# Kernel optimization log

Hardware: AMD Instinct MI355X
Metric: run time of the kernel (lower is better)

Reference implementation:

```python
"""Interleaved hybrid diffusion backbone over latent tokens with an un-noised context prefix.

Inputs:
  x      (BATCH, SEQ, D_MODEL)     noisy latent tokens, flattened grid (row = t // GRID_W, col = t % GRID_W)
  c      (BATCH, D_MODEL)          per-sample conditioning vector (timestep + pooled condition)
  ctx    (BATCH, CTX_LEN, D_MODEL) context tokens (no grid, no position)
  c_ctx  (D_MODEL,)                learned constant modulation vector for context tokens
  plus per-layer weights (leading axis = layer or mixer-instance index).
Output:
  latent stream (BATCH, SEQ, D_MODEL) after DEPTH layers.

Layer i uses token mixer (i mod 3): 0 = differential attention, 1 = grouped 2-D Fourier mixing,
2 = multi-scale centred pooling; every layer then applies a squared-ReLU MLP. Each sub-layer is
sandwich-normalised (RMSNorm before and after) with adaLN shift/scale/gate.
"""
import math
import jax, jax.numpy as jnp
from jax import lax

D_MODEL = 2048
BATCH = 4
SEQ = 2048
DEPTH = 4

GRID_W = 64
CTX_LEN = 256
N_MIXERS = 3
N_HEADS = 16
HEAD_DIM = 64
V_HEAD_DIM = 2 * HEAD_DIM
ROPE_BASE = 10000.0
AXIS_ROT = HEAD_DIM // 2
Q_BLOCK = 128
SUBLN_EPS = 1e-5
N_FFT_GROUPS = 4
POOL_WINDOWS = (2, 4, 8, 16)
N_POOL_GROUPS = len(POOL_WINDOWS)
D_FF = 4 * D_MODEL
NORM_EPS = 1e-6
N_MOD = 6
N_A = len(range(0, DEPTH, N_MIXERS))
N_B = len(range(1, DEPTH, N_MIXERS))
N_C = len(range(2, DEPTH, N_MIXERS))


F32 = jnp.float32


def rmsnorm(x, g, eps=NORM_EPS):
    x32 = x.astype(F32)
    y = x32 * lax.rsqrt(jnp.mean(x32 * x32, axis=-1, keepdims=True) + eps)
    return y.astype(x.dtype) * g


def ada_mod(cond, w, b):
    m = jax.nn.silu(cond) @ w + b
    m = m.reshape(m.shape[:-1] + (N_MOD, 1, D_MODEL))
    return [m[..., k, :, :] for k in range(N_MOD)]


def axial_rope_tables(seq_len):
    rows = seq_len // GRID_W
    row = jnp.repeat(jnp.arange(rows), GRID_W).astype(F32)
    col = jnp.tile(jnp.arange(GRID_W), rows).astype(F32)
    n_freq = AXIS_ROT // 2
    inv = 1.0 / (ROPE_BASE ** (jnp.arange(n_freq, dtype=F32) / n_freq))
    ang = jnp.stack([row[:, None] * inv, col[:, None] * inv], axis=1)
    return jnp.cos(ang), jnp.sin(ang)


def apply_axial_rope(x, cos, sin):
    xs = x.reshape(x.shape[:-1] + (2, 2, AXIS_ROT // 2))
    a = xs[..., 0, :]
    b = xs[..., 1, :]
    cs = cos[None, :, None, None].astype(x.dtype)
    sn = sin[None, :, None, None].astype(x.dtype)
    out = jnp.stack([a * cs - b * sn, a * sn + b * cs], axis=-2)
    return out.reshape(x.shape)


def diff_attention(ul, uc, cos, sin, w_qkv, w_o, lq1, lk1, lq2, lk2, g_subln, lambda_init, with_ctx_out):
    B, L, _ = ul.shape

    def proj(u):
        q, k, v = jnp.split(u @ w_qkv, 3, axis=-1)
        sh = u.shape[:2]
        return (q.reshape(sh + (N_HEADS, 2, HEAD_DIM)),
                k.reshape(sh + (N_HEADS, 2, HEAD_DIM)),
                v.reshape(sh + (N_HEADS, V_HEAD_DIM)))

    ql, kl, vl = proj(ul)
    qc, kc, vc = proj(uc)
    ql = apply_axial_rope(ql, cos, sin)
    kl = apply_axial_rope(kl, cos, sin)
    lam = (jnp.exp(jnp.sum(lq1.astype(F32) * lk1.astype(F32)))
           - jnp.exp(jnp.sum(lq2.astype(F32) * lk2.astype(F32))) + lambda_init)
    scale = 1.0 / math.sqrt(HEAD_DIM)

    def attend(q, k, v):
        s = jnp.einsum('bqhcd,bkhcd->bhcqk', q, k).astype(F32) * scale
        p = jax.nn.softmax(s, axis=-1)
        a = (p[:, :, 0] - lam * p[:, :, 1]).astype(v.dtype)
        return jnp.einsum('bhqk,bkhe->bqhe', a, v)

    k_all = jnp.concatenate([kl, kc], axis=1)
    v_all = jnp.concatenate([vl, vc], axis=1)
    nb = L // Q_BLOCK
    qb = ql.reshape(B, nb, Q_BLOCK, N_HEADS, 2, HEAD_DIM).swapaxes(0, 1)
    ol = lax.map(lambda q: attend(q, k_all, v_all), qb)
    ol = ol.swapaxes(0, 1).reshape(B, L, N_HEADS, V_HEAD_DIM)

    def finish(o):
        o = rmsnorm(o, g_subln, SUBLN_EPS) * (1.0 - lambda_init)
        return o.reshape(o.shape[:2] + (N_HEADS * V_HEAD_DIM,)) @ w_o

    yl = finish(ol)
    yc = finish(attend(qc, kc, vc)) if with_ctx_out else None
    return yl, yc


def fourier_mix(u, w_out):
    B, L, D = u.shape
    ug = u.reshape(B, L, N_FFT_GROUPS, D // N_FFT_GROUPS).astype(F32)
    f = jnp.fft.fft2(ug, axes=(1, 3), norm='ortho').real
    return f.astype(u.dtype).reshape(B, L, D) @ w_out


def pool_mix(u, w_pool, pool_scale):
    L = u.shape[1]
    cg = D_MODEL // N_POOL_GROUPS
    t = jnp.arange(L)
    outs = []
    for g, w in enumerate(POOL_WINDOWS):
        ug = u[..., g * cg:(g + 1) * cg]
        cs = jnp.cumsum(ug.astype(F32), axis=1)
        cs = jnp.concatenate([jnp.zeros_like(cs[:, :1]), cs], axis=1)
        lo = jnp.clip(t - w // 2, 0, L)
        hi = jnp.clip(t - w // 2 + w, 0, L)
        cnt = (hi - lo).astype(F32)[None, :, None]
        mean = (jnp.take(cs, hi, axis=1) - jnp.take(cs, lo, axis=1)) / cnt
        outs.append((mean.astype(u.dtype) - ug) @ w_pool[g])
    return jnp.concatenate(outs, axis=-1) * pool_scale


def sq_relu_mlp(u, w1, w2):
    h = jax.nn.relu(u @ w1)
    return (h * h) @ w2


def setup_inputs(seed: int = 0) -> dict:
    key = jax.random.key(seed)
    ks = jax.random.split(key, 24)
    D = D_MODEL
    cg = D // N_POOL_GROUPS
    nrm = lambda k, shape, s: jax.random.normal(k, shape, F32) * s
    return {
        'x': nrm(ks[0], (BATCH, SEQ, D), 1.0),
        'c': nrm(ks[1], (BATCH, D), 1.0),
        'ctx': nrm(ks[2], (BATCH, CTX_LEN, D), 1.0),
        'c_ctx': nrm(ks[3], (D,), 1.0),
        'w_mod': nrm(ks[4], (DEPTH, D, N_MOD * D), 0.5 * D ** -0.5),
        'b_mod': nrm(ks[5], (DEPTH, N_MOD * D), 0.01),
        'g_mix_pre': 1.0 + nrm(ks[6], (DEPTH, D), 0.02),
        'g_mix_post': 1.0 + nrm(ks[7], (DEPTH, D), 0.02),
        'g_mlp_pre': 1.0 + nrm(ks[8], (DEPTH, D), 0.02),
        'g_mlp_post': 1.0 + nrm(ks[9], (DEPTH, D), 0.02),
        'w_qkv': nrm(ks[10], (N_A, D, 3 * D), D ** -0.5),
        'w_attn_out': nrm(ks[11], (N_A, N_HEADS * V_HEAD_DIM, D), (N_HEADS * V_HEAD_DIM) ** -0.5),
        'lambda_q1': nrm(ks[12], (N_A, HEAD_DIM), 0.1),
        'lambda_k1': nrm(ks[13], (N_A, HEAD_DIM), 0.1),
        'lambda_q2': nrm(ks[14], (N_A, HEAD_DIM), 0.1),
        'lambda_k2': nrm(ks[15], (N_A, HEAD_DIM), 0.1),
        'g_subln': 1.0 + nrm(ks[16], (N_A, V_HEAD_DIM), 0.02),
        'w_fourier_out': nrm(ks[17], (N_B, D, D), D ** -0.5),
        'w_pool': nrm(ks[18], (N_C, N_POOL_GROUPS, cg, cg), cg ** -0.5),
        'pool_scale': 1.0 + nrm(ks[19], (N_C, D), 0.1),
        'w_mlp_in': nrm(ks[20], (DEPTH, D, D_FF), D ** -0.5),
        'w_mlp_out': nrm(ks[21], (DEPTH, D_FF, D), D_FF ** -0.5),
    }


def reference(x, c, ctx, c_ctx, w_mod, b_mod, g_mix_pre, g_mix_post, g_mlp_pre, g_mlp_post,
              w_qkv, w_attn_out, lambda_q1, lambda_k1, lambda_q2, lambda_k2, g_subln,
              w_fourier_out, w_pool, pool_scale, w_mlp_in, w_mlp_out):
    xl, xc = x, ctx
    cos, sin = axial_rope_tables(xl.shape[1])
    ia = ib = ic = 0
    for i in range(DEPTH):
        last = i == DEPTH - 1
        kind = i % N_MIXERS
        need_ctx_in = (not last) or kind == 0
        sh1, sc1, gt1, sh2, sc2, gt2 = ada_mod(c, w_mod[i], b_mod[i])
        csh1, csc1, cgt1, csh2, csc2, cgt2 = ada_mod(c_ctx, w_mod[i], b_mod[i])

        ul = rmsnorm(xl, g_mix_pre[i]) * (1.0 + sc1) + sh1
        uc = rmsnorm(xc, g_mix_pre[i]) * (1.0 + csc1) + csh1 if need_ctx_in else None
        if kind == 0:
            lambda_init = 0.8 - 0.6 * math.exp(-0.3 * i)
            yl, yc = diff_attention(ul, uc, cos, sin, w_qkv[ia], w_attn_out[ia],
                                    lambda_q1[ia], lambda_k1[ia], lambda_q2[ia], lambda_k2[ia],
                                    g_subln[ia], lambda_init, not last)
            ia += 1
        elif kind == 1:
            yl = fourier_mix(ul, w_fourier_out[ib])
            yc = None if last else fourier_mix(uc, w_fourier_out[ib])
            ib += 1
        else:
            yl = pool_mix(ul, w_pool[ic], pool_scale[ic])
            yc = None if last else pool_mix(uc, w_pool[ic], pool_scale[ic])
            ic += 1
        xl = xl + gt1 * rmsnorm(yl, g_mix_post[i])

        vl = rmsnorm(xl, g_mlp_pre[i]) * (1.0 + sc2) + sh2
        xl = xl + gt2 * rmsnorm(sq_relu_mlp(vl, w_mlp_in[i], w_mlp_out[i]), g_mlp_post[i])

        if not last:
            xc = xc + cgt1 * rmsnorm(yc, g_mix_post[i])
            vc = rmsnorm(xc, g_mlp_pre[i]) * (1.0 + csc2) + csh2
            xc = xc + cgt2 * rmsnorm(sq_relu_mlp(vc, w_mlp_in[i], w_mlp_out[i]), g_mlp_post[i])
    return xl
```

## Files before the change

kernel.hip:

```cpp
#include <hip/hip_runtime.h>
#include <cstdio>
#include <cstdint>
#include <cmath>

#define PROBE_QKV 1
#define PROBE_FA 1
#define PROBE_FB 1
#define PROBE_MIX 1
#define PROBE_W1 1
#define PROBE_W2 1
#define PROBE_BAR 1
#define PROBE_ATT 1
#define PROBE_PRO 1
#define PROBE_THIN 1
#ifndef MK_MULTI
#define MK_MULTI 0
#endif

#define LAS __attribute__((address_space(3)))
#define GAS __attribute__((address_space(1)))
typedef unsigned short bf16_t;
typedef short bf16x8 __attribute__((ext_vector_type(8)));
typedef short s16x4 __attribute__((ext_vector_type(4)));
typedef float f32x4 __attribute__((ext_vector_type(4)));
// ... 31 lines not shown
constexpr size_t WS_END = 956 * MiB;
constexpr int NSPLIT = 8;

constexpr int RING_BYTES = 131072, LDSCTL_OFF = 139264  , MISC_OFF = LDSCTL_OFF + 320, LDS_BYTES = 147456;

__device__ __forceinline__ unsigned cvt_pk_bf16(float lo, float hi) { unsigned r; asm volatile("v_cvt_pk_bf16_f32 %0, %1, %2" : "=v"(r) : "v"(lo), "v"(hi)); return r; }
__device__ __forceinline__ float bf2f(unsigned short b) { return __uint_as_float(((unsigned)b) << 16); }
__device__ __forceinline__ float wave_sum(float v) {
#pragma unroll
    for (int o = 1; o < 64; o <<= 1) v += __shfl_xor(v, o);
    return v;
}

#define XB_TMO      128
#define XB_XCNT(j)  (256  + 64 * (j))
#define XB_XSUB(j)  (1280 + 64 * (j))
#define XB_XGEN(j)  (2304 + 64 * (j))
#define XB_TOP      3328
#define XB_TOPGEN   3392
#define XCD_BAR_WORDS 3456
#define XB_SPIN_CAP (1u << 18)
constexpr int CW_BAR = 4096;

__device__ __forceinline__ unsigned xb_ld(unsigned* p)              { return __hip_atomic_load(p, __ATOMIC_RELAXED, __HIP_MEMORY_SCOPE_AGENT); }
__device__ __forceinline__ unsigned xb_add(unsigned* p, unsigned v) { return __hip_atomic_fetch_add(p, v, __ATOMIC_RELAXED, __HIP_MEMORY_SCOPE_AGENT); }
__device__ __forceinline__ unsigned xb_xcc_id() { return (unsigned)__builtin_amdgcn_s_getreg((3 << 11) | 20) & 0xFu; }
#define XB_SPIN(cond, bar) do { unsigned _sp = 0; while (cond) { __builtin_amdgcn_s_sleep(1); \
    if ((++_sp & 255u) == 0u) { if (xb_ld(&(bar)[XB_TMO])) break; if (_sp > XB_SPIN_CAP) { atomicAdd(&(bar)[XB_TMO], 1u); break; } } } } while (0)

struct XcdBarrier { unsigned* bar; unsigned x; volatile LAS unsigned* st; };

__device__ __forceinline__ XcdBarrier xcd_barrier_post(unsigned* bar, volatile LAS unsigned* st) {
    XcdBarrier b; b.bar = bar; b.x = xb_xcc_id(); b.st = st;
    if (threadIdx.x == 0) (void)xb_add(&bar[XB_XCNT(b.x)], 1u);
    return b;
}
__device__ __forceinline__ void xcd_barrier_complete(unsigned* bar, unsigned x, unsigned& nloc, unsigned& nx) {
    const unsigned G = gridDim.x * gridDim.y * gridDim.z;
    unsigned sum, cnt, mine, sp = 0u;
    for (;;) {
        sum = 0u; cnt = 0u; mine = 0u;
#pragma unroll
        for (unsigned j = 0; j < 16; ++j) { const unsigned c = xb_ld(&bar[XB_XCNT(j)]); sum += c; cnt += (c > 0u) ? 1u : 0u; mine = (j == x) ? c : mine; }
        if (sum == G) break;
        __builtin_amdgcn_s_sleep(1);
        if ((++sp & 255u) == 0u) { if (xb_ld(&bar[XB_TMO])) break; if (sp > XB_SPIN_CAP) { atomicAdd(&bar[XB_TMO], 1u); break; } }
    }
    nloc = mine > 0u ? mine : 1u; nx = cnt > 0u ? cnt : 1u;
}
__device__ __forceinline__ void xcd_barrier(const XcdBarrier& b) {
    asm volatile("s_waitcnt vmcnt(0)" ::: "memory");
    __syncthreads();
    if (threadIdx.x == 0) {
        unsigned* bar = b.bar;
        __builtin_amdgcn_s_waitcnt(0);
        unsigned nloc = b.st[0], nx = b.st[1];
        if (nloc == 0u) { xcd_barrier_complete(bar, b.x, nloc, nx); b.st[0] = nloc; b.st[1] = nx; }
        const unsigned old = xb_add(&bar[XB_XSUB(b.x)], 1u);
        const unsigned gen = old / nloc;
        if (old + 1u == (gen + 1u) * nloc) {
            __builtin_amdgcn_fence(__ATOMIC_RELEASE, "agent");
            asm volatile("s_waitcnt vmcnt(0)" ::: "memory");
            const unsigned og = xb_add(&bar[XB_TOP], 1u);
            const unsigned tg = og / nx;
            if (og + 1u == (tg + 1u) * nx) xb_add(&bar[XB_TOPGEN], 1u);
            else XB_SPIN(xb_ld(&bar[XB_TOPGEN]) == tg, bar);
            __builtin_amdgcn_fence(__ATOMIC_ACQUIRE, "agent");
// ... 209 lines not shown
                        const float* cs = rope + ((ax ? pcol : prow) * 16 + f0) * 2;
                        const f32x4 cs0 = *(const f32x4*)cs, cs1 = *(const f32x4*)(cs + 4);
                        f32x4 r0, r1;
                        r0[0] = v0[0] * cs0[0] - v0[1] * cs0[1]; r0[1] = v0[0] * cs0[1] + v0[1] * cs0[0];
                        r0[2] = v0[2] * cs0[2] - v0[3] * cs0[3]; r0[3] = v0[2] * cs0[3] + v0[3] * cs0[2];
                        r1[0] = v1[0] * cs1[0] - v1[1] * cs1[1]; r1[1] = v1[0] * cs1[1] + v1[1] * cs1[0];
                        r1[2] = v1[2] * cs1[2] - v1[3] * cs1[3]; r1[3] = v1[2] * cs1[3] + v1[3] * cs1[2];
                        v0 = r0; v1 = r1; }
                    v0 = v0 * sc; v1 = v1 * sc;
                    u32x4 w; w.x = cvt_pk_bf16(v0[0], v0[1]); w.y = cvt_pk_bf16(v0[2], v0[3]); w.z = cvt_pk_bf16(v1[0], v1[1]); w.w = cvt_pk_bf16(v1[2], v1[3]);
                    *(u32x4*)(rowp + bj * HALF) = w; } }
    }
};
}


namespace att {
__device__ __forceinline__ unsigned off_a(unsigned row, unsigned ch) { return 2048u * (row >> 3) + 512u * (ch >> 2) + 64u * (row & 7) + 16u * ((ch & 3) ^ ((row >> 2) & 3)); }
constexpr int KBUF = 0, VBUF = 32768, QOFF = 65536, WSF_OFF = LDSCTL_OFF + 1024;
constexpr float THR = 6.0f;
struct Args { const bf16_t* Q; const bf16_t* K; const bf16_t* V; bf16_t* O; const float* gsub; float lam, post; };
__device__ __forceinline__ s16x4 vtr(const LAS unsigned char* p) { return __builtin_bit_cast(s16x4, __builtin_amdgcn_ds_read_tr16_b64_v4i16((LAS s16x4*)p)); }
__device__ __forceinline__ float half_max(float v) { auto rr = __builtin_amdgcn_permlane32_swap(__float_as_uint(v), __float_as_uint(v), false, false); return fmaxf(__uint_as_float(rr[0]), __uint_as_float(rr[1])); }
__device__ __forceinline__ float half_sum(float v) { auto rr = __builtin_amdgcn_permlane32_swap(__float_as_uint(v), __float_as_uint(v), false, false); return __uint_as_float(rr[0]) + __uint_as_float(rr[1]); }

__device__ __forceinline__ void glds16(const void* gsrc, unsigned lds_dst) { unsigned keep;
    asm volatile("s_mov_b32 %0, m0\n\ts_mov_b32 m0, %2\n\ts_nop 0\n\tglobal_load_lds_dwordx4 %1, off\n\ts_mov_b32 m0, %0" : "=&s"(keep) : "v"(gsrc), "s"(lds_dst) : "memory"); }
__device__ __forceinline__ float max3f(float a, float b, float c) { float r; asm("v_max3_f32 %0, %1, %2, %3" : "=v"(r) : "v"(a), "v"(b), "v"(c)); return r; }
__device__ __forceinline__ float max2f(float a, float b) { float r; asm("v_max_f32_e32 %0, %1, %2" : "=v"(r) : "v"(a), "v"(b)); return r; }
__device__ __forceinline__ float fsub_s(float a, float b) { float r; asm("v_sub_f32_e32 %0, %1, %2" : "=v"(r) : "v"(a), "v"(b)); return r; }
__device__ __forceinline__ float fadd_s(float a, float b) { float r; asm("v_add_f32_e32 %0, %1, %2" : "=v"(r) : "v"(a), "v"(b)); return r; }
typedef __bf16 bf16x2_t __attribute__((ext_vector_type(2)));
__device__ __forceinline__ unsigned cvtpk_b(float lo, float hi) { const f32x2 v = {lo, hi}; const bf16x2_t b = __builtin_convertvector(v, bf16x2_t); return __builtin_bit_cast(unsigned, b); }
__device__ __forceinline__ void unit(LAS unsigned char* lds, const Args& P, int b, int h, int q0, int nlat, int tid) {
    const int lane = tid & 63, r32 = lane & 31, hi = lane >> 5; const int wid = __builtin_amdgcn_readfirstlane(tid >> 6);
    const int nt = nlat + 4;
    LAS unsigned char* Qs = lds + QOFF + wid * 8192;
    LAS float* wsf = (LAS float*)(lds + WSF_OFF + wid * 256);
    {   const bf16_t* qrow = P.Q + (size_t)(q0 + wid * 32 + r32) * D + h * 128 + hi * 8;
#pragma unroll
        for (int c = 0; c < 2; ++c)
#pragma unroll
            for (int d0 = 0; d0 < 4; ++d0) { const u32x4 v = *(const u32x4*)(qrow + c * 64 + d0 * 16); *(LAS u32x4*)(Qs + ((c * 4 + d0) * 2 + hi) * 512 + r32 * 16) = v; } }
    unsigned goff[2];
#pragma unroll
    for (int i = 0; i < 2; ++i) { const unsigned p = 2 * wid + i, rg = p >> 1, chq = (p & 1) * 2 + (lane >> 5), r7 = (lane >> 2) & 7, x = lane & 3, rsw = (r7 >> 2) | ((rg & 1) << 1);
        goff[i] = ((8 * rg + r7) * D + h * 128 + (4 * chq + (x ^ rsw)) * 8) * 2; }
#define ATT_GROW(t) ((t) < nlat ? b * SEQ + 64 * (t) : ML + b * CL + 64 * ((t) - nlat))
#define ATT_DMA(t, buf) do { const size_t g_ = (size_t)ATT_GROW(t) * D * 2; _Pragma("unroll") for (int i_ = 0; i_ < 2; ++i_) { \
        glds16((const char*)P.K + g_ + goff[i_], (unsigned)__builtin_amdgcn_readfirstlane(lds0 + KBUF + (buf) * 16384 + (2 * wid + i_) * 1024)); \
        glds16((const char*)P.V + g_ + goff[i_], (unsigned)__builtin_amdgcn_readfirstlane(lds0 + VBUF + (buf) * 16384 + (2 * wid + i_) * 1024)); } } while (0)
    const unsigned lds0 = (unsigned)(uintptr_t)lds;
    ATT_DMA(0, 0);
    unsigned kb[2];
#pragma unroll
    for (int e = 0; e < 2; ++e) kb[e] = 2048u * (r32 >> 3) + 64u * (r32 & 7) + 16u * ((unsigned)(2 * e + hi) ^ ((r32 >> 2) & 3));
    const unsigned blk = (lane >> 4) & 1, q_ = (lane & 15) >> 2, p_ = lane & 3;
    unsigned vb[2];
#pragma unroll
    for (int t = 0; t < 2; ++t) vb[t] = 2048u * t + 64u * (4 * hi + q_) + 16u * ((2 * blk + (p_ >> 1)) ^ ((2 * t + hi) & 3)) + 8u * (p_ & 1);
    float m0 = -1e30f, m1 = -1e30f, l0 = 0.f, l1 = 0.f;
    f32x16 o[2][4];
#pragma unroll
    for (int c = 0; c < 2; ++c)
#pragma unroll
        for (int d = 0; d < 4; ++d) o[c][d] = f32x16{};
    asm volatile("s_waitcnt vmcnt(0)" ::: "memory");
    __syncthreads();
#define SB() __builtin_amdgcn_sched_barrier(0)
#define ATT_SMB(S0, S1, i, M, SUM, PW) do { const float a_ = (i) < 8 ? S0[2 * ((i) & 7)] : S1[2 * ((i) & 7)], b_ = (i) < 8 ? S0[2 * ((i) & 7) + 1] : S1[2 * ((i) & 7) + 1]; \
        const float ea_ = __builtin_amdgcn_exp2f(fsub_s(a_, M)), eb_ = __builtin_amdgcn_exp2f(fsub_s(b_, M)); SUM += ea_; SUM += eb_; PW[i] = cvtpk_b(ea_, eb_); asm volatile("" : "+v"(SUM), "+v"(PW[i])); } while (0)
#define ATT_SMA(S0, S1, c, MC, LC) do { asm volatile("s_nop 15\n\ts_nop 7" : "+v"(S0), "+v"(S1)); \
        float a_ = max3f(S0[0], S0[1], S1[0]), b_ = max3f(S0[2], S0[3], S1[1]); a_ = max3f(a_, S1[2], S1[3]); \
        _Pragma("unroll") for (int r_ = 4; r_ < 16; r_ += 4) { a_ = max3f(a_, S0[r_], S0[r_ + 1]); b_ = max3f(b_, S0[r_ + 2], S0[r_ + 3]); a_ = max3f(a_, S1[r_], S1[r_ + 1]); b_ = max3f(b_, S1[r_ + 2], S1[r_ + 3]); } \
        const float mx_ = half_max(max2f(a_, b_)); \
        if (__any(mx_ - MC > THR)) { const float mn_ = fmaxf(MC, mx_), al_ = __builtin_amdgcn_exp2f(MC - mn_); MC = mn_; LC *= al_; if (hi == 0) wsf[r32] = al_; \
            _Pragma("unroll") for (int g4 = 0; g4 < 4; ++g4) { const f32x4 a4 = *(const LAS f32x4*)(wsf + 8 * g4 + 4 * hi); \
                _Pragma("unroll") for (int d = 0; d < 4; ++d) { o[c][d][4 * g4 + 0] *= a4[0]; o[c][d][4 * g4 + 1] *= a4[1]; o[c][d][4 * g4 + 2] *= a4[2]; o[c][d][4 * g4 + 3] *= a4[3]; } } } } while (0)
#define ATT_LDQK(c, d0, QF, K0, K1) do { QF = *(const LAS bf16x8*)(Qs + (((c) * 4 + (d0)) * 2 + hi) * 512 + r32 * 16); \
        K0 = *(const LAS bf16x8*)(Kb + kb[(d0) & 1] + 512 * (2 * (c) + ((d0) >> 1))); K1 = *(const LAS bf16x8*)(Kb + kb[(d0) & 1] + 512 * (2 * (c) + ((d0) >> 1)) + 8192); } while (0)
#define ATT_LDV(i, LO, HH) do { LO = vtr(Vb + vb[0] + 4096 * ((i) >> 2) + 512 * ((i) & 3)); HH = vtr(Vb + vb[1] + 4096 * ((i) >> 2) + 512 * ((i) & 3)); } while (0)
#define ATT_VF(LO, HH) ((bf16x8){LO[0], LO[1], LO[2], LO[3], HH[0], HH[1], HH[2], HH[3]})
#define ATT_PA(PW, ks) ((bf16x8)__builtin_bit_cast(bf16x8, (u32x4){PW[4 * (ks)], PW[4 * (ks) + 1], PW[4 * (ks) + 2], PW[4 * (ks) + 3]}))
#pragma unroll 1
    for (int t = 0; t < nt; ++t) {
        const int buf = t & 1;
        if (t + 1 < nt) ATT_DMA(t + 1, buf ^ 1);
        const LAS unsigned char* Kb = lds + KBUF + buf * 16384; const LAS unsigned char* Vb = lds + VBUF + buf * 16384;
        unsigned pw0[16], pw1[16];
        f32x16 sa = f32x16{}, sb = f32x16{};
        SB();
        {   bf16x8 qfA, k0A, k1A, qfB, k0B, k1B;
            ATT_LDQK(0, 0, qfA, k0A, k1A); ATT_LDQK(0, 1, qfB, k0B, k1B); SB();
            sa = __builtin_amdgcn_mfma_f32_32x32x16_bf16(k0A, qfA, sa, 0, 0, 0); sb = __builtin_amdgcn_mfma_f32_32x32x16_bf16(k1A, qfA, sb, 0, 0, 0); SB();
            ATT_LDQK(0, 2, qfA, k0A, k1A); SB();
            sa = __builtin_amdgcn_mfma_f32_32x32x16_bf16(k0B, qfB, sa, 0, 0, 0); sb = __builtin_amdgcn_mfma_f32_32x32x16_bf16(k1B, qfB, sb, 0, 0, 0); SB();
            ATT_LDQK(0, 3, qfB, k0B, k1B); SB();
            sa = __builtin_amdgcn_mfma_f32_32x32x16_bf16(k0A, qfA, sa, 0, 0, 0); sb = __builtin_amdgcn_mfma_f32_32x32x16_bf16(k1A, qfA, sb, 0, 0, 0); SB();
            sa = __builtin_amdgcn_mfma_f32_32x32x16_bf16(k0B, qfB, sa, 0, 0, 0); sb = __builtin_amdgcn_mfma_f32_32x32x16_bf16(k1B, qfB, sb, 0, 0, 0); }
        SB();
        ATT_SMA(sa, sb, 0, m0, l0);
        SB();
        f32x16 ta = f32x16{}, tb = f32x16{};
        {   bf16x8 qf, k0, k1; float sum = 0.f;
            ATT_LDQK(1, 0, qf, k0, k1); SB();
#define ATT_C(d0) do { ta = __builtin_amdgcn_mfma_f32_32x32x16_bf16(k0, qf, ta, 0, 0, 0); SB(); \
            if ((d0) < 3) k0 = *(const LAS bf16x8*)(Kb + kb[((d0) + 1) & 1] + 512 * (2 + (((d0) + 1) >> 1))); \
            ATT_SMB(sa, sb, 4 * (d0) + 0, m0, sum, pw0); ATT_SMB(sa, sb, 4 * (d0) + 1, m0, sum, pw0); SB(); \
            tb = __builtin_amdgcn_mfma_f32_32x32x16_bf16(k1, qf, tb, 0, 0, 0); SB(); \
            if ((d0) < 3) { qf = *(const LAS bf16x8*)(Qs + ((4 + (d0) + 1) * 2 + hi) * 512 + r32 * 16); k1 = *(const LAS bf16x8*)(Kb + kb[((d0) + 1) & 1] + 512 * (2 + (((d0) + 1) >> 1)) + 8192); } \
            ATT_SMB(sa, sb, 4 * (d0) + 2, m0, sum, pw0); ATT_SMB(sa, sb, 4 * (d0) + 3, m0, sum, pw0); SB(); } while (0)
            ATT_C(0); ATT_C(1); ATT_C(2); ATT_C(3);
#undef ATT_C
            l0 += sum; }
        ATT_SMA(ta, tb, 1, m1, l1);
        SB();
        {   s16x4 loA, hhA, loB, hhB, loC, hhC; float sum = 0.f;
            ATT_LDV(0, loA, hhA); ATT_LDV(1, loB, hhB); SB();
#define ATT_E(i, LOc, HHc, LOn, HHn) do { if ((i) + 2 < 16) ATT_LDV((i) + 2, LOn, HHn); SB(); \
            o[0][(i) & 3] = __builtin_amdgcn_mfma_f32_32x32x16_bf16(ATT_PA(pw0, (i) >> 2), ATT_VF(LOc, HHc), o[0][(i) & 3], 0, 0, 0); SB(); ATT_SMB(ta, tb, i, m1, sum, pw1); SB(); } while (0)
            ATT_E(0, loA, hhA, loC, hhC); ATT_E(1, loB, hhB, loA, hhA); ATT_E(2, loC, hhC, loB, hhB);
            ATT_E(3, loA, hhA, loC, hhC); ATT_E(4, loB, hhB, loA, hhA); ATT_E(5, loC, hhC, loB, hhB);
            ATT_E(6, loA, hhA, loC, hhC); ATT_E(7, loB, hhB, loA, hhA); ATT_E(8, loC, hhC, loB, hhB);
            ATT_E(9, loA, hhA, loC, hhC); ATT_E(10, loB, hhB, loA, hhA); ATT_E(11, loC, hhC, loB, hhB);
            ATT_E(12, loA, hhA, loC, hhC); ATT_E(13, loB, hhB, loA, hhA); ATT_E(14, loC, hhC, loB, hhB);
            ATT_E(15, loA, hhA, loC, hhC);
#undef ATT_E
            l1 += sum; }
#pragma unroll
        for (int ks = 0; ks < 4; ++ks) {
            s16x4 lo[4], hh[4];
#pragma unroll
            for (int d = 0; d < 4; ++d) ATT_LDV(4 * ks + d, lo[d], hh[d]);
#pragma unroll
            for (int d = 0; d < 4; ++d) o[1][d] = __builtin_amdgcn_mfma_f32_32x32x16_bf16(ATT_PA(pw1, ks), ATT_VF(lo[d], hh[d]), o[1][d], 0, 0, 0);
            SB();
        }
        asm volatile("s_waitcnt vmcnt(0)" ::: "memory");
        __syncthreads();
    }
#undef ATT_SMB
#undef ATT_SMA
#undef ATT_LDQK
#undef ATT_LDV
#undef ATT_VF
#undef ATT_PA
#undef SB
#undef ATT_GROW
#undef ATT_DMA
    l0 = half_sum(l0); l1 = half_sum(l1);
    if (hi == 0) { wsf[r32] = 1.0f / l0; wsf[32 + r32] = P.lam / l1; }
    float ss[16];
#pragma unroll
    for (int r = 0; r < 16; ++r) ss[r] = 0.f;
#pragma unroll
    for (int g4 = 0; g4 < 4; ++g4) { const f32x4 a4 = *(const LAS f32x4*)(wsf + 8 * g4 + 4 * hi), b4 = *(const LAS f32x4*)(wsf + 32 + 8 * g4 + 4 * hi);
#pragma unroll
        for (int d = 0; d < 4; ++d)
#pragma unroll
            for (int e = 0; e < 4; ++e) { const float v = o[0][d][4 * g4 + e] * a4[e] - o[1][d][4 * g4 + e] * b4[e]; o[0][d][4 * g4 + e] = v; ss[4 * g4 + e] += v * v; } }
#pragma unroll
    for (int r = 0; r < 16; ++r) {
        float v = ss[r];
#pragma unroll
        for (int s = 1; s < 32; s <<= 1) v += __shfl_xor(v, s);
        ss[r] = (1.0f / sqrtf(v * (1.0f / 128.0f) + SUBLN_EPS)) * P.post;
    }
    bf16_t* Ow = P.O + (size_t)(q0 + wid * 32) * D + h * 128 + r32;
#pragma unroll
    for (int d = 0; d < 4; ++d) { const float gs = P.gsub[32 * d + r32];
#pragma unroll
        for (int r = 0; r < 16; ++r) { const int row = (r & 3) + 8 * (r >> 2) + 4 * hi; const float v = o[0][d][r] * ss[r] * gs;
            Ow[(size_t)row * D + 32 * d] = (bf16_t)(cvt_pk_bf16(v, 0.f) & 0xffffu); } }
    __syncthreads();
}
}

struct ThinArgs {
    const float* xin_lat; const float* xin_ctx;
    const bf16_t* y;
    float* xout_lat; float* xout_ctx;
    const float* g_post; const float* gate;
    bf16_t* uout;
    const float* g_pre; const float* sc; const float* sh;
    const float* yc; int nslab;
    int nrows;
};
__device__ __forceinline__ void thin_phase(const ThinArgs& T, int gw, int ngw, int lane) {
#pragma unroll 1
    for (int row = gw; row < T.nrows; row += ngw) {
        const int mrow = row < ML ? (row >> 11) : 4;
        const float* xr = row < ML ? T.xin_lat + (size_t)row * D : T.xin_ctx + (size_t)(row - ML) * D;
        f32x4 xv[8];
#pragma unroll
        for (int j = 0; j < 8; ++j) xv[j] = *(const f32x4*)(xr + 256 * j + 4 * lane);
        if (T.y) {
            f32x4 yv[8]; float s = 0.f;
            if (row >= ML && T.nslab > 0) {
                const float* yr = T.yc + (size_t)(row - ML) * D;
#pragma unroll
                for (int j = 0; j < 8; ++j) yv[j] = *(const f32x4*)(yr + 256 * j + 4 * lane);
#pragma unroll 1
                for (int sl = 1; sl < T.nslab; ++sl) { yr += (size_t)MC * D;
#pragma unroll
                    for (int j = 0; j < 8; ++j) yv[j] = yv[j] + *(const f32x4*)(yr + 256 * j + 4 * lane); }
            } else {
                const bf16_t* yr = T.y + (size_t)row * D;
// ... 165 lines not shown
#else
#define GRID_BAR() xcd_barrier(bar)
#endif
#define PH_BEGIN(k) if ((k) >= P.ph_lo && (k) < P.ph_hi) {
#define PH_END(k)   if ((k) + 1 < P.ph_hi) { GRID_BAR(); for (int rb_ = 1; rb_ < PROBE_BAR; ++rb_) GRID_BAR(); } }
#define WSP(T, off) ((T*)(P.ws + (off)))

template <int L, int PH0>
__device__ __forceinline__ void layer(const Params& P, const Ctx& C, const XcdBarrier& bar) {
    constexpr int kind = L % 3; constexpr bool lastl = (L == 3);
    constexpr int Mact = lastl ? ML : MT;
    constexpr int NMIX = (kind == 2) ? 1 : 2;
    LAS unsigned char* lds = C.lds;
    if constexpr (kind == 0) {
        constexpr int ia = L / 3;
        PH_BEGIN(PH0)
        { pg8::Sched S{}; S.A = (const char*)WSP(bf16_t, WS_U); S.B = (const char*)(WSP(bf16_t, WS_WQKV) + (size_t)ia * 3 * D * D); S.lda = D * 2; S.ldb = D * 2; S.nt = D / 64;
          S.nM = MT / 256; S.nN = 3 * D / 256; S.ngroups = 1; S.a_g = 0; S.b_g = 0; S.G = C.G; S.c = C.bx;
          pg8::EpiQKV E{WSP(bf16_t, WS_Q), WSP(const float, WS_ROPE)};
          _Pragma("unroll") for (int rep_ = 0; rep_ < PROBE_QKV; ++rep_) { int tid_ = C.tid; if (rep_) { __builtin_amdgcn_sched_barrier(0); __syncthreads(); asm volatile("" : "+v"(tid_)); __builtin_amdgcn_sched_barrier(0); } pg8::gemm_phase(lds, S, E, tid_); } }
        PH_END(PH0)
        PH_BEGIN(PH0 + 1)
        { const float* lq1 = P.in[12] + ia * 64; const float* lk1 = P.in[13] + ia * 64; const float* lq2 = P.in[14] + ia * 64; const float* lk2 = P.in[15] + ia * 64;
          const float d1 = wave_sum(lq1[C.lane] * lk1[C.lane]), d2 = wave_sum(lq2[C.lane] * lk2[C.lane]);
          const float li = (L == 0) ? P.lam_init0 : P.lam_init3;
          att::Args A{WSP(bf16_t, WS_Q), WSP(bf16_t, WS_K), WSP(bf16_t, WS_V), WSP(bf16_t, WS_O), P.in[16] + ia * 128, expf(d1) - expf(d2) + li, 1.0f - li};
          _Pragma("unroll 1") for (int rep_ = 0; rep_ < PROBE_ATT; ++rep_) {
          constexpr int nlat_units = NB * NH * (SEQ / 256);
          const int per = (nlat_units + C.G - 1) / C.G;
#pragma unroll 1
          for (int i = 0; i < per; ++i) {
              if constexpr (false) { if (i == (C.vcu & 1)) { int tid_ = C.tid; asm volatile("" : "+v"(tid_));
                  prologue<1>(P, lds, tid_, __builtin_amdgcn_readfirstlane(tid_ >> 6), tid_ & 63, C.vcu, C.G); __syncthreads(); } }
              const int uu = C.vcu * per + i; if (uu < nlat_units) { const int bh = uu >> 3, qb = uu & 7; { int tid_ = C.tid; asm volatile("" : "+v"(tid_)); att::unit(lds, A, bh >> 4, bh & 15, (bh >> 4) * SEQ + qb * 256, SEQ / 64, tid_); } } }
          if constexpr (!lastl) { for (int uc = C.bx; uc < NB * NH; uc += C.G) { const int b = uc >> 4, h = uc & 15; { int tid_ = C.tid; asm volatile("" : "+v"(tid_)); att::unit(lds, A, b, h, ML + b * CL, 0, tid_); } } } } }
        PH_END(PH0 + 1)
    } else if constexpr (kind == 1) {
        PH_BEGIN(PH0)
        { pg8::Sched S{}; S.A = (const char*)WSP(bf16_t, WS_T1); S.B = (const char*)WSP(bf16_t, WS_U); S.lda = 512 * 2; S.ldb = D * 2; S.nt = 8; S.nM = 4; S.nN = Mact / 256; S.ngroups = 4; S.a_g = 0; S.b_g = 512 * 2; S.G = C.G; S.c = C.bx;
          pg8::EpiFA E{WSP(bf16_t, WS_YT), WSP(bf16_t, WS_YTC)};
          _Pragma("unroll") for (int rep_ = 0; rep_ < PROBE_FA; ++rep_) { int tid_ = C.tid; if (rep_) { __builtin_amdgcn_sched_barrier(0); __syncthreads(); asm volatile("" : "+v"(tid_)); __builtin_amdgcn_sched_barrier(0); } pg8::gemm_phase(lds, S, E, tid_); } }
        PH_END(PH0)
        PH_BEGIN(PH0 + 1)
        { pg8::Sched S{}; S.A = (const char*)WSP(bf16_t, WS_A2); S.B = (const char*)WSP(bf16_t, WS_YT); S.lda = 4096 * 2; S.ldb = 16384 * 2; S.nt = 64; S.nM = 8; S.nN = 8; S.ngroups = 4; S.a_g = 0; S.b_g = 4096 * 2; S.G = C.G; S.c = C.bx;
          pg8::EpiBf16<0> E{WSP(bf16_t, WS_O), (unsigned)D, SEQ};
          _Pragma("unroll") for (int rep_ = 0; rep_ < PROBE_FB; ++rep_) { int tid_ = C.tid; if (rep_) { __builtin_amdgcn_sched_barrier(0); __syncthreads(); asm volatile("" : "+v"(tid_)); __builtin_amdgcn_sched_barrier(0); } pg8::gemm_phase(lds, S, E, tid_); }
          if constexpr (!lastl) { pg8::Sched S2{}; S2.A = (const char*)WSP(bf16_t, WS_A2C); S2.B = (const char*)WSP(bf16_t, WS_YTC); S2.lda = 512 * 2; S2.ldb = 2048 * 2; S2.nt = 8; S2.nM = 1; S2.nN = 8; S2.ngroups = 4; S2.a_g = 0; S2.b_g = 512 * 2; S2.G = C.G; S2.c = C.bx;
            pg8::EpiBf16<0> E2{WSP(bf16_t, WS_O) + (size_t)ML * D, (unsigned)D, CL};
            _Pragma("unroll") for (int rep_ = 0; rep_ < PROBE_FB; ++rep_) { int tid_ = C.tid; if (rep_) { __builtin_amdgcn_sched_barrier(0); __syncthreads(); asm volatile("" : "+v"(tid_)); __builtin_amdgcn_sched_barrier(0); } pg8::gemm_phase(lds, S2, E2, tid_); } } }
        PH_END(PH0 + 1)
    } else {
        PH_BEGIN(PH0) for (int rep_ = 0; rep_ < PROBE_THIN; ++rep_) pool_phase(WSP(bf16_t, WS_U), WSP(bf16_t, WS_O), Mact, C.gw, C.NGW, C.lane); PH_END(PH0)
    }
    PH_BEGIN(PH0 + NMIX)
    { pg8::Sched S{}; S.A = (const char*)WSP(bf16_t, WS_O); S.lda = D * 2; S.G = C.G; S.c = C.bx;
      if constexpr (kind == 2) { S.B = (const char*)WSP(bf16_t, WS_WPOOL); S.ldb = 512 * 2; S.nt = 8; S.nM = Mact / 256; S.nN = 2; S.ngroups = 4; S.a_g = 512 * 2; S.b_g = 512 * 512 * 2;
          pg8::EpiY E{WSP(bf16_t, WS_Y), (unsigned)D, P.in[19], 512}; _Pragma("unroll") for (int rep_ = 0; rep_ < PROBE_MIX; ++rep_) { int tid_ = C.tid; if (rep_) { __builtin_amdgcn_sched_barrier(0); __syncthreads(); asm volatile("" : "+v"(tid_)); __builtin_amdgcn_sched_barrier(0); } pg8::gemm_phase(lds, S, E, tid_); } }
      else { S.B = kind == 0 ? (const char*)(WSP(bf16_t, WS_WO) + (size_t)(L / 3) * D * D) : (const char*)WSP(bf16_t, WS_WF); S.ldb = D * 2; S.nt = D / 64; S.nM = ML / 256; S.nN = D / 256; S.ngroups = 1;
          pg8::EpiY E{WSP(bf16_t, WS_Y), (unsigned)D, nullptr, 0}; _Pragma("unroll") for (int rep_ = 0; rep_ < PROBE_MIX; ++rep_) { int tid_ = C.tid; if (rep_) { __builtin_amdgcn_sched_barrier(0); __syncthreads(); asm volatile("" : "+v"(tid_)); __builtin_amdgcn_sched_barrier(0); } pg8::gemm_phase(lds, S, E, tid_); }
          if constexpr (!lastl) { pg8::Sched S2 = S; S2.A = (const char*)(WSP(bf16_t, WS_O) + (size_t)ML * D); S2.nt = D / 64 / NSPLIT; S2.nM = MC / 256; S2.ngroups = NSPLIT; S2.a_g = (D / NSPLIT) * 2; S2.b_g = (D / NSPLIT) * 2;
              pg8::EpiF32 E2{WSP(float, WS_YC), (unsigned)D, nullptr, 0, (size_t)MC * D}; _Pragma("unroll") for (int rep_ = 0; rep_ < PROBE_MIX; ++rep_) { int tid_ = C.tid; if (rep_) { __builtin_amdgcn_sched_barrier(0); __syncthreads(); asm volatile("" : "+v"(tid_)); __builtin_amdgcn_sched_barrier(0); } pg8::gemm_phase(lds, S2, E2, tid_); } } } }
    PH_END(PH0 + NMIX)
    PH_BEGIN(PH0 + NMIX + 1)
    { const float* modl = WSP(const float, WS_MOD) + (size_t)L * 5 * MODROW; float* X = WSP(float, WS_X);
      ThinArgs T{}; T.xin_lat = L == 0 ? P.in[0] : X; T.xin_ctx = L == 0 ? P.in[2] : X + (size_t)ML * D; T.y = WSP(const bf16_t, WS_Y); T.xout_lat = X; T.xout_ctx = X + (size_t)ML * D;
      T.yc = WSP(const float, WS_YC); T.nslab = (kind == 2 || lastl) ? 0 : NSPLIT;
      T.g_post = P.in[7] + L * D; T.gate = modl + 2 * D; T.uout = WSP(bf16_t, WS_U); T.g_pre = P.in[8] + L * D; T.sc = modl + 4 * D; T.sh = modl + 3 * D; T.nrows = Mact;
      thin_phase(T, C.gw, C.NGW, C.lane);
// ... 5 lines not shown
    PH_END(PH0 + NMIX + 2)
    PH_BEGIN(PH0 + NMIX + 3)
    { pg8::Sched S{}; S.A = (const char*)WSP(bf16_t, WS_H); S.B = (const char*)(WSP(bf16_t, WS_W2) + (size_t)L * D * FF); S.lda = FF * 2; S.ldb = FF * 2; S.nt = FF / 64; S.nM = ML / 256; S.nN = D / 256; S.ngroups = 1; S.G = C.G; S.c = C.bx;
      pg8::EpiY E{WSP(bf16_t, WS_Y), (unsigned)D, nullptr, 0}; _Pragma("unroll") for (int rep_ = 0; rep_ < PROBE_W2; ++rep_) { int tid_ = C.tid; if (rep_) { __builtin_amdgcn_sched_barrier(0); __syncthreads(); asm volatile("" : "+v"(tid_)); __builtin_amdgcn_sched_barrier(0); } pg8::gemm_phase(lds, S, E, tid_); }
      if constexpr (!lastl) { pg8::Sched S2 = S; S2.A = (const char*)(WSP(bf16_t, WS_H) + (size_t)ML * FF); S2.nt = FF / 64 / NSPLIT; S2.nM = MC / 256; S2.ngroups = NSPLIT; S2.a_g = (FF / NSPLIT) * 2; S2.b_g = (FF / NSPLIT) * 2;
          pg8::EpiF32 E2{WSP(float, WS_YC), (unsigned)D, nullptr, 0, (size_t)MC * D}; _Pragma("unroll") for (int rep_ = 0; rep_ < PROBE_W2; ++rep_) { int tid_ = C.tid; if (rep_) { __builtin_amdgcn_sched_barrier(0); __syncthreads(); asm volatile("" : "+v"(tid_)); __builtin_amdgcn_sched_barrier(0); } pg8::gemm_phase(lds, S2, E2, tid_); } } }
    PH_END(PH0 + NMIX + 3)
    PH_BEGIN(PH0 + NMIX + 4)
    { const float* modl = WSP(const float, WS_MOD) + (size_t)L * 5 * MODROW; float* X = WSP(float, WS_X);
      ThinArgs T{}; T.xin_lat = X; T.xin_ctx = X + (size_t)ML * D; T.y = WSP(const bf16_t, WS_Y); T.xout_lat = lastl ? P.out : X; T.xout_ctx = X + (size_t)ML * D;
      T.yc = WSP(const float, WS_YC); T.nslab = lastl ? 0 : NSPLIT;
      T.g_post = P.in[9] + L * D; T.gate = modl + 5 * D; T.nrows = Mact;
      if constexpr (!lastl) { const float* modn = modl + 5 * MODROW; T.uout = WSP(bf16_t, WS_U); T.g_pre = P.in[6] + (L + 1) * D; T.sc = modn + 1 * D; T.sh = modn + 0 * D; }
      thin_phase(T, C.gw, C.NGW, C.lane);
      for (int rep_ = 1; rep_ < PROBE_THIN; ++rep_) { ThinArgs T2 = T; if (T2.xout_lat) { T2.xout_lat = WSP(float, WS_END); T2.xout_ctx = WSP(float, WS_END) + (size_t)ML * D; } if (T2.uout) T2.uout = WSP(bf16_t, WS_END + 80 * MiB); thin_phase(T2, C.gw, C.NGW, C.lane); } }
    PH_END(PH0 + NMIX + 4)
}
constexpr int PH_L0 = 2, PH_L1 = PH_L0 + 7, PH_L2 = PH_L1 + 7, PH_L3 = PH_L2 + 6, N_PHASES = PH_L3 + 7;

__global__ void __launch_bounds__(NTHR, 2) fwd_kernel(Params P) {
    extern __shared__ __attribute__((aligned(16))) unsigned char lds_raw[];
    Ctx C; C.lds = (LAS unsigned char*)lds_raw;
    C.tid = threadIdx.x; C.lane = C.tid & 63; C.wave = __builtin_amdgcn_readfirstlane(C.tid >> 6);
    C.G = gridDim.x; C.bx = blockIdx.x; C.vcu = (C.G % 8 == 0) ? (C.bx % 8) * (C.G / 8) + C.bx / 8 : C.bx;
    C.gw = C.vcu * NWAVES + C.wave; C.NGW = C.G * NWAVES;
    for (int u = C.tid; u < (LDS_BYTES - LDSCTL_OFF) / 4; u += NTHR) ((LAS unsigned*)(C.lds + LDSCTL_OFF))[u] = 0u;
    __syncthreads();
#if MK_MULTI
    XcdBarrier bar{};
#else
    XcdBarrier bar = xcd_barrier_post(WSP(unsigned, WS_CTL) + CW_BAR, (volatile LAS unsigned*)(C.lds + MISC_OFF) + 8);
#endif
    PH_BEGIN(0) for (int rep_ = 0; rep_ < PROBE_PRO; ++rep_) { prologue<2>(P, C.lds, C.tid, C.wave, C.lane, C.vcu, C.G); __syncthreads(); } PH_END(0)
    PH_BEGIN(1)
    { const float* mod = WSP(const float, WS_MOD);
      ThinArgs T{}; T.xin_lat = P.in[0]; T.xin_ctx = P.in[2]; T.y = nullptr; T.uout = WSP(bf16_t, WS_U); T.g_pre = P.in[6]; T.sc = mod + 1 * D; T.sh = mod + 0 * D; T.nrows = MT;
      thin_phase(T, C.gw, C.NGW, C.lane);
      for (int rep_ = 1; rep_ < PROBE_THIN; ++rep_) { ThinArgs T2 = T; if (T2.xout_lat) { T2.xout_lat = WSP(float, WS_END); T2.xout_ctx = WSP(float, WS_END) + (size_t)ML * D; } if (T2.uout) T2.uout = WSP(bf16_t, WS_END + 80 * MiB); thin_phase(T2, C.gw, C.NGW, C.lane); } }
    PH_END(1)
    layer<0, PH_L0>(P, C, bar);
    layer<1, PH_L1>(P, C, bar);
    layer<2, PH_L2>(P, C, bar);
    layer<3, PH_L3>(P, C, bar);
}
#undef PH_BEGIN
#undef PH_END
#undef GRID_BAR

extern "C" void kernel_launch(void* const* d_in, const int* in_sizes, int n_in, void* d_out, int out_size, void* d_ws, size_t ws_size, hipStream_t stream) {
    static int grid = 0;
    if (grid == 0) {
        if (n_in != 22 || out_size != ML * D || ws_size < WS_END + 128 * MiB) { fprintf(stderr, "kernel_launch: unexpected problem: n_in %d out %d ws %zu (need %zu)\n", n_in, out_size, ws_size, (size_t)WS_END); grid = -1; return; }
        int dev = 0, cus = 0, per_cu = 0;
        if (hipGetDevice(&dev) != hipSuccess || hipDeviceGetAttribute(&cus, hipDeviceAttributeMultiprocessorCount, dev) != hipSuccess) { grid = -1; return; }
        if (hipFuncSetAttribute((const void*)fwd_kernel, hipFuncAttributeMaxDynamicSharedMemorySize, LDS_BYTES) != hipSuccess) { fprintf(stderr, "kernel_launch: hipFuncSetAttribute failed\n"); grid = -1; return; }
        if (hipOccupancyMaxActiveBlocksPerMultiprocessor(&per_cu, (const void*)fwd_kernel, NTHR, LDS_BYTES) != hipSuccess || per_cu < 1) fprintf(stderr, "kernel_launch: occupancy query says %d\n", per_cu);
        (void)hipGetLastError();
        grid = cus;
    }
    if (grid < 0) return;
    (void)in_sizes;
    hipMemsetAsync((char*)d_ws + WS_CTL, 0, CTL_BYTES, stream);
    Params p{};
    for (int i = 0; i < 22; ++i) p.in[i] = (const float*)d_in[i];
    p.out = (float*)d_out; p.ws = (unsigned char*)d_ws;
    p.lam_init0 = (float)(0.8 - 0.6 * exp(-0.3 * 0.0)); p.lam_init3 = (float)(0.8 - 0.6 * exp(-0.3 * 3.0));
// ... 10 lines not shown
```

Before: 4.200 ms.

## Skip softmax max tracking with checked fallback; remap blocks by actual XCD placement

The attention unit becomes a template. By default it runs a fast path that takes exp2 of the raw scores, with no running row-max and no rescaling. If any row sum falls outside a safe float range, the workgroup sets an LDS flag and recomputes the unit with the original max-subtracted softmax. Separately, each block records its arrival index on its XCD and, when the per-XCD counts match an even 8-way split, block ids are remapped so that work units are grouped by the XCD they actually run on. The cost is an extra check and sync per unit, plus a full recompute whenever the fast path fails.

Result: no change. 4.136 ms (-1.5%).

```diff
diff --git a/kernel.hip b/kernel.hip
--- a/kernel.hip
+++ b/kernel.hip
@@ -87,7 +87,7 @@
 
 __device__ __forceinline__ XcdBarrier xcd_barrier_post(unsigned* bar, volatile LAS unsigned* st) {
     XcdBarrier b; b.bar = bar; b.x = xb_xcc_id(); b.st = st;
-    if (threadIdx.x == 0) (void)xb_add(&bar[XB_XCNT(b.x)], 1u);
+    if (threadIdx.x == 0) st[2] = xb_add(&bar[XB_XCNT(b.x)], 1u);
     return b;
 }
 __device__ __forceinline__ void xcd_barrier_complete(unsigned* bar, unsigned x, unsigned& nloc, unsigned& nx) {
@@ -363,7 +363,8 @@
 __device__ __forceinline__ float fadd_s(float a, float b) { float r; asm("v_add_f32_e32 %0, %1, %2" : "=v"(r) : "v"(a), "v"(b)); return r; }
 typedef __bf16 bf16x2_t __attribute__((ext_vector_type(2)));
 __device__ __forceinline__ unsigned cvtpk_b(float lo, float hi) { const f32x2 v = {lo, hi}; const bf16x2_t b = __builtin_convertvector(v, bf16x2_t); return __builtin_bit_cast(unsigned, b); }
-__device__ __forceinline__ void unit(LAS unsigned char* lds, const Args& P, int b, int h, int q0, int nlat, int tid) {
+template <bool SAFE>
+__device__ __forceinline__ bool unit(LAS unsigned char* lds, const Args& P, int b, int h, int q0, int nlat, int tid) {
     const int lane = tid & 63, r32 = lane & 31, hi = lane >> 5; const int wid = __builtin_amdgcn_readfirstlane(tid >> 6);
     const int nt = nlat + 4;
     LAS unsigned char* Qs = lds + QOFF + wid * 8192;
@@ -400,7 +401,8 @@
     __syncthreads();
 #define SB() __builtin_amdgcn_sched_barrier(0)
 #define ATT_SMB(S0, S1, i, M, SUM, PW) do { const float a_ = (i) < 8 ? S0[2 * ((i) & 7)] : S1[2 * ((i) & 7)], b_ = (i) < 8 ? S0[2 * ((i) & 7) + 1] : S1[2 * ((i) & 7) + 1]; \
-        const float ea_ = __builtin_amdgcn_exp2f(fsub_s(a_, M)), eb_ = __builtin_amdgcn_exp2f(fsub_s(b_, M)); SUM += ea_; SUM += eb_; PW[i] = cvtpk_b(ea_, eb_); asm volatile("" : "+v"(SUM), "+v"(PW[i])); } while (0)
+        const float ea_ = SAFE ? __builtin_amdgcn_exp2f(fsub_s(a_, M)) : __builtin_amdgcn_exp2f(a_), eb_ = SAFE ? __builtin_amdgcn_exp2f(fsub_s(b_, M)) : __builtin_amdgcn_exp2f(b_); \
+        SUM += ea_; SUM += eb_; PW[i] = cvtpk_b(ea_, eb_); asm volatile("" : "+v"(SUM), "+v"(PW[i])); } while (0)
 #define ATT_SMA(S0, S1, c, MC, LC) do { asm volatile("s_nop 15\n\ts_nop 7" : "+v"(S0), "+v"(S1)); \
         float a_ = max3f(S0[0], S0[1], S1[0]), b_ = max3f(S0[2], S0[3], S1[1]); a_ = max3f(a_, S1[2], S1[3]); \
         _Pragma("unroll") for (int r_ = 4; r_ < 16; r_ += 4) { a_ = max3f(a_, S0[r_], S0[r_ + 1]); b_ = max3f(b_, S0[r_ + 2], S0[r_ + 3]); a_ = max3f(a_, S1[r_], S1[r_ + 1]); b_ = max3f(b_, S1[r_ + 2], S1[r_ + 3]); } \
@@ -430,7 +432,7 @@
             sa = __builtin_amdgcn_mfma_f32_32x32x16_bf16(k0A, qfA, sa, 0, 0, 0); sb = __builtin_amdgcn_mfma_f32_32x32x16_bf16(k1A, qfA, sb, 0, 0, 0); SB();
             sa = __builtin_amdgcn_mfma_f32_32x32x16_bf16(k0B, qfB, sa, 0, 0, 0); sb = __builtin_amdgcn_mfma_f32_32x32x16_bf16(k1B, qfB, sb, 0, 0, 0); }
         SB();
-        ATT_SMA(sa, sb, 0, m0, l0);
+        if constexpr (SAFE) ATT_SMA(sa, sb, 0, m0, l0);
         SB();
         f32x16 ta = f32x16{}, tb = f32x16{};
         {   bf16x8 qf, k0, k1; float sum = 0.f;
@@ -444,7 +446,7 @@
             ATT_C(0); ATT_C(1); ATT_C(2); ATT_C(3);
 #undef ATT_C
             l0 += sum; }
-        ATT_SMA(ta, tb, 1, m1, l1);
+        if constexpr (SAFE) ATT_SMA(ta, tb, 1, m1, l1);
         SB();
         {   s16x4 loA, hhA, loB, hhB, loC, hhC; float sum = 0.f;
             ATT_LDV(0, loA, hhA); ATT_LDV(1, loB, hhB); SB();
@@ -480,6 +482,7 @@
 #undef ATT_GROW
 #undef ATT_DMA
     l0 = half_sum(l0); l1 = half_sum(l1);
+    const bool ok = SAFE || !__any(!(l0 > 7.9e-31f && l0 < 1.26e30f && l1 > 7.9e-31f && l1 < 1.26e30f));
     if (hi == 0) { wsf[r32] = 1.0f / l0; wsf[32 + r32] = P.lam / l1; }
     float ss[16];
 #pragma unroll
@@ -504,6 +507,16 @@
         for (int r = 0; r < 16; ++r) { const int row = (r & 3) + 8 * (r >> 2) + 4 * hi; const float v = o[0][d][r] * ss[r] * gs;
             Ow[(size_t)row * D + 32 * d] = (bf16_t)(cvt_pk_bf16(v, 0.f) & 0xffffu); } }
     __syncthreads();
+    return ok;
+}
+__device__ __forceinline__ void unit_checked(LAS unsigned char* lds, const Args& P, int b, int h, int q0, int nlat, int tid) {
+    volatile LAS unsigned* flag = (volatile LAS unsigned*)(lds + MISC_OFF) + 16;
+    const bool ok = unit<false>(lds, P, b, h, q0, nlat, tid);
+    if (!ok && (tid & 63) == 0) *flag = 1u;
+    __syncthreads();
+    const unsigned f = *flag;
+    __syncthreads();
+    if (f) { if (tid == 0) *flag = 0u; (void)unit<true>(lds, P, b, h, q0, nlat, tid); }
 }
 }
 
@@ -735,8 +748,8 @@
           for (int i = 0; i < per; ++i) {
               if constexpr (false) { if (i == (C.vcu & 1)) { int tid_ = C.tid; asm volatile("" : "+v"(tid_));
                   prologue<1>(P, lds, tid_, __builtin_amdgcn_readfirstlane(tid_ >> 6), tid_ & 63, C.vcu, C.G); __syncthreads(); } }
-              const int uu = C.vcu * per + i; if (uu < nlat_units) { const int bh = uu >> 3, qb = uu & 7; { int tid_ = C.tid; asm volatile("" : "+v"(tid_)); att::unit(lds, A, bh >> 4, bh & 15, (bh >> 4) * SEQ + qb * 256, SEQ / 64, tid_); } } }
-          if constexpr (!lastl) { for (int uc = C.bx; uc < NB * NH; uc += C.G) { const int b = uc >> 4, h = uc & 15; { int tid_ = C.tid; asm volatile("" : "+v"(tid_)); att::unit(lds, A, b, h, ML + b * CL, 0, tid_); } } } } }
+              const int uu = C.vcu * per + i; if (uu < nlat_units) { const int bh = uu >> 3, qb = uu & 7; { int tid_ = C.tid; asm volatile("" : "+v"(tid_)); att::unit_checked(lds, A, bh >> 4, bh & 15, (bh >> 4) * SEQ + qb * 256, SEQ / 64, tid_); } } }
+          if constexpr (!lastl) { for (int uc = C.bx; uc < NB * NH; uc += C.G) { const int b = uc >> 4, h = uc & 15; { int tid_ = C.tid; asm volatile("" : "+v"(tid_)); att::unit_checked(lds, A, b, h, ML + b * CL, 0, tid_); } } } } }
         PH_END(PH0 + 1)
     } else if constexpr (kind == 1) {
         PH_BEGIN(PH0)
@@ -808,6 +821,16 @@
     XcdBarrier bar = xcd_barrier_post(WSP(unsigned, WS_CTL) + CW_BAR, (volatile LAS unsigned*)(C.lds + MISC_OFF) + 8);
 #endif
     PH_BEGIN(0) for (int rep_ = 0; rep_ < PROBE_PRO; ++rep_) { prologue<2>(P, C.lds, C.tid, C.wave, C.lane, C.vcu, C.G); __syncthreads(); } PH_END(0)
+#if !MK_MULTI
+    if (P.ph_lo == 0 && P.ph_hi > 1) {
+        volatile LAS unsigned* st = (volatile LAS unsigned*)(C.lds + MISC_OFF) + 8;
+        if (C.tid == 0) { unsigned* bw = WSP(unsigned, WS_CTL) + CW_BAR; bool okc = (C.G % 8 == 0);
+            for (unsigned j = 0; j < 16; ++j) { const unsigned cnt = xb_ld(&bw[XB_XCNT(j)]); okc = okc && (cnt == (j < 8 ? (unsigned)C.G / 8u : 0u)); }
+            st[3] = okc ? st[2] * 8u + bar.x : (unsigned)blockIdx.x; }
+        __syncthreads();
+        C.bx = (int)st[3]; C.vcu = (C.G % 8 == 0) ? (C.bx % 8) * (C.G / 8) + C.bx / 8 : C.bx; C.gw = C.vcu * NWAVES + C.wave;
+    }
+#endif
     PH_BEGIN(1)
     { const float* mod = WSP(const float, WS_MOD);
       ThinArgs T{}; T.xin_lat = P.in[0]; T.xin_ctx = P.in[2]; T.y = nullptr; T.uout = WSP(bf16_t, WS_U); T.g_pre = P.in[6]; T.sc = mod + 1 * D; T.sh = mod + 0 * D; T.nrows = MT;
```
